# Kernel optimization log

Hardware: AMD Instinct MI355X
Metric: run time of the kernel (lower is better)

Reference implementation:

```python
"""Hybrid decoder layer with parallel head groups (Hymba-style integration).

Inputs: x (BATCH, SEQ, D_MODEL) float32 plus learned parameters (per-layer parameters
stacked over a leading DEPTH axis). 16 learned meta tokens are prepended (positions
0..15), the trunk runs over SEQ+16 positions, and the meta positions are dropped:
output (BATCH, SEQ, D_MODEL).

Per layer:
  h = h + W_out . concat[ pool_mixer(u), diff_attention(q, k, v) ],  [u|q|k|v] = RMSNorm(h) W_in
  h = h + ConvGLU(RMSNorm(h))
All mixers are causal. No positional encoding (NoPE); order comes from causal masking,
the trailing pooling windows and the causal depthwise convolution in the FFN.
"""
import math
import jax, jax.numpy as jnp
from jax import lax

D_MODEL = 1024
BATCH = 2
SEQ = 8192
DEPTH = 1

N_META = 16
MIX_WIDTH = D_MODEL
POOL_WIDTH = MIX_WIDTH // 2
POOL_WINDOWS = (2, 4, 8, 16)
POOL_GROUPS = len(POOL_WINDOWS)
POOL_GROUP_DIM = POOL_WIDTH // POOL_GROUPS
ATTN_WIDTH = MIX_WIDTH - POOL_WIDTH
N_HEADS = 4
V_DIM = ATTN_WIDTH // N_HEADS
QK_DIM = V_DIM // 2
QK_COLS = N_HEADS * 2 * QK_DIM
IN_COLS = POOL_WIDTH + 2 * QK_COLS + ATTN_WIDTH
D_FF = 2816
CONV_WIDTH = 3
Q_BLOCK = 128
EPS = 1e-6


def rmsnorm(x, g):
    xf = x.astype(jnp.float32)
    y = xf * lax.rsqrt(jnp.mean(xf * xf, axis=-1, keepdims=True) + EPS)
    return (y * g.astype(jnp.float32)).astype(x.dtype)


def causal_multiscale_pool(u):
    """u: (B, L, POOL_WIDTH). Per channel group g: trailing mean over POOL_WINDOWS[g]
    positions (cumulative-sum form, count clipped at the sequence start) minus the token.
    Returns (B, L, POOL_GROUPS, POOL_GROUP_DIM) in float32."""
    B, L, _ = u.shape
    ug = u.reshape(B, L, POOL_GROUPS, POOL_GROUP_DIM).astype(jnp.float32)
    cs = jnp.cumsum(ug, axis=1)
    t = jnp.arange(L)
    outs = []
    for g, w in enumerate(POOL_WINDOWS):
        c = cs[:, :, g]
        prev = jnp.pad(c, ((0, 0), (w, 0), (0, 0)))[:, :L]
        cnt = jnp.minimum(t + 1, w).astype(jnp.float32)[None, :, None]
        outs.append((c - prev) / cnt - ug[:, :, g])
    return jnp.stack(outs, axis=2)


def diff_attention(q, k, v, lam, lam_init, subln_g):
    """q, k: (B, L, H, 2, QK_DIM) (QK-normed); v: (B, L, H, V_DIM).
    out_h = RMSNorm((softmax(q1 k1^T/sqrt(d)) - lam * softmax(q2 k2^T/sqrt(d))) V) * (1 - lam_init),
    causal, swept over 128-query blocks. Returns (B, L, ATTN_WIDTH)."""
    B, L = q.shape[:2]
    Lp = -(-L // Q_BLOCK) * Q_BLOCK
    pad = Lp - L
    q = jnp.pad(q, ((0, 0), (0, pad), (0, 0), (0, 0), (0, 0)))
    k = jnp.pad(k, ((0, 0), (0, pad), (0, 0), (0, 0), (0, 0)))
    v = jnp.pad(v, ((0, 0), (0, pad), (0, 0), (0, 0)))
    kt = k.transpose(0, 2, 3, 1, 4)
    vt = v.transpose(0, 2, 1, 3)
    nblk = Lp // Q_BLOCK
    qb = q.reshape(B, nblk, Q_BLOCK, N_HEADS, 2, QK_DIM).transpose(1, 0, 3, 4, 2, 5)
    key_pos = jnp.arange(Lp)
    scale = QK_DIM ** -0.5

    def one_block(args):
        qblk, i = args
        s = jnp.einsum('bhcqd,bhckd->bhcqk', qblk, kt).astype(jnp.float32) * scale
        q_pos = i * Q_BLOCK + jnp.arange(Q_BLOCK)
        mask = key_pos[None, :] <= q_pos[:, None]
        s = jnp.where(mask, s, -jnp.inf)
        p = jax.nn.softmax(s, axis=-1)
        a = p[:, :, 0] - lam * p[:, :, 1]
        return jnp.einsum('bhqk,bhkd->bqhd', a.astype(vt.dtype), vt)

    o = lax.map(one_block, (qb, jnp.arange(nblk)))
    o = o.transpose(1, 0, 2, 3, 4).reshape(B, Lp, N_HEADS, V_DIM)[:, :L]
    o = rmsnorm(o, subln_g) * (1.0 - lam_init)
    return o.reshape(B, L, ATTN_WIDTH)


def conv_glu_ffn(h, w_up, conv_w, conv_b, w_down):
    """Gated MLP with a causal depthwise conv (width 3) between up-projection and activation."""
    u = h @ w_up
    L = u.shape[1]
    up = jnp.pad(u, ((0, 0), (CONV_WIDTH - 1, 0), (0, 0)))
    c = up[:, 0:L] * conv_w[0] + up[:, 1:L + 1] * conv_w[1] + up[:, 2:L + 2] * conv_w[2] + conv_b
    gate, val = jnp.split(c, 2, axis=-1)
    return (jax.nn.silu(gate) * val) @ w_down


def setup_inputs(seed: int = 0) -> dict:
    key = jax.random.key(seed)
    ks = jax.random.split(key, 20)
    f32 = jnp.float32
    nrm = lambda k, shape, s: (jax.random.normal(k, shape, f32) * s)
    Dp = DEPTH
    return {
        "x": nrm(ks[0], (BATCH, SEQ, D_MODEL), 1.0),
        "meta_tokens": nrm(ks[1], (N_META, D_MODEL), 1.0),
        "norm_mix_g": 1.0 + nrm(ks[2], (Dp, D_MODEL), 0.02),
        "w_in": nrm(ks[3], (Dp, D_MODEL, IN_COLS), D_MODEL ** -0.5),
        "w_pool": nrm(ks[4], (Dp, POOL_GROUPS, POOL_GROUP_DIM, POOL_GROUP_DIM), POOL_GROUP_DIM ** -0.5),
        "b_pool": nrm(ks[5], (Dp, POOL_GROUPS, POOL_GROUP_DIM), 0.02),
        "pool_scale": 1.0 + nrm(ks[6], (Dp, POOL_WIDTH), 0.05),
        "q_norm_g": 1.0 + nrm(ks[7], (Dp, QK_DIM), 0.02),
        "k_norm_g": 1.0 + nrm(ks[8], (Dp, QK_DIM), 0.02),
        "lambda_q1": nrm(ks[9], (Dp, QK_DIM), 0.1),
        "lambda_k1": nrm(ks[10], (Dp, QK_DIM), 0.1),
        "lambda_q2": nrm(ks[11], (Dp, QK_DIM), 0.1),
        "lambda_k2": nrm(ks[12], (Dp, QK_DIM), 0.1),
        "subln_g": 1.0 + nrm(ks[13], (Dp, V_DIM), 0.02),
        "w_out": nrm(ks[14], (Dp, MIX_WIDTH, D_MODEL), MIX_WIDTH ** -0.5),
        "norm_ffn_g": 1.0 + nrm(ks[15], (Dp, D_MODEL), 0.02),
        "w_up": nrm(ks[16], (Dp, D_MODEL, 2 * D_FF), D_MODEL ** -0.5),
        "conv_w": nrm(ks[17], (Dp, CONV_WIDTH, 2 * D_FF), 0.3) + jnp.array([0.0, 0.0, 1.0], f32)[None, :, None],
        "conv_b": nrm(ks[18], (Dp, 2 * D_FF), 0.02),
        "w_down": nrm(ks[19], (Dp, D_FF, D_MODEL), D_FF ** -0.5),
    }


def reference(x, meta_tokens, norm_mix_g, w_in, w_pool, b_pool, pool_scale, q_norm_g, k_norm_g,
              lambda_q1, lambda_k1, lambda_q2, lambda_k2, subln_g, w_out, norm_ffn_g,
              w_up, conv_w, conv_b, w_down):
    B = x.shape[0]
    meta = jnp.broadcast_to(meta_tokens[None].astype(x.dtype), (B, N_META, D_MODEL))
    h = jnp.concatenate([meta, x], axis=1)
    L = h.shape[1]
    for i in range(DEPTH):
        lam_init = 0.8 - 0.6 * math.exp(-0.3 * i)
        n = rmsnorm(h, norm_mix_g[i])
        proj = n @ w_in[i]
        u, q, k, v = jnp.split(proj, [POOL_WIDTH, POOL_WIDTH + QK_COLS, POOL_WIDTH + 2 * QK_COLS], axis=-1)
        pooled = causal_multiscale_pool(u)
        ya = jnp.einsum('blgc,gcd->blgd', pooled, w_pool[i].astype(jnp.float32)) + b_pool[i].astype(jnp.float32)
        ya = (ya.reshape(B, L, POOL_WIDTH) * pool_scale[i].astype(jnp.float32)).astype(h.dtype)
        q = rmsnorm(q.reshape(B, L, N_HEADS, 2, QK_DIM), q_norm_g[i])
        k = rmsnorm(k.reshape(B, L, N_HEADS, 2, QK_DIM), k_norm_g[i])
        v = v.reshape(B, L, N_HEADS, V_DIM)
        lam = (jnp.exp(jnp.sum(lambda_q1[i].astype(jnp.float32) * lambda_k1[i].astype(jnp.float32)))
               - jnp.exp(jnp.sum(lambda_q2[i].astype(jnp.float32) * lambda_k2[i].astype(jnp.float32)))
               + lam_init)
        yb = diff_attention(q, k, v, lam, lam_init, subln_g[i])
        mix = jnp.concatenate([ya, yb], axis=-1)
        h = h + mix @ w_out[i]
        h = h + conv_glu_ffn(rmsnorm(h, norm_ffn_g[i]), w_up[i], conv_w[i], conv_b[i], w_down[i])
    return h[:, N_META:]
```

## Files before the change

### kernel.hip

```cpp
#include <hip/hip_runtime.h>
#include <cstdio>
#include <cstdint>
namespace pg8 {
#define PG8_LAS __attribute__((address_space(3)))
typedef unsigned short bf16_t;
typedef short bf16x8 __attribute__((ext_vector_type(8)));
typedef float f32x4 __attribute__((ext_vector_type(4)));
typedef unsigned u32x4 __attribute__((ext_vector_type(4)));
constexpr int BM = 256, BK = 64, HALF = 128, HTB = HALF * BK * 2  , STAGE_BYTES = 8 * HTB, NXCD = 8, WGM = 8;

__host__ __device__ __forceinline__ int lds_byte(int r, int c) { const int st = (r >> 4) * 2 + (c >> 5), rr = r & 15, cc = c & 31, ob = rr * 64 + cc * 2; return st * 1024 + (ob ^ (((ob >> 9) & 1) << 5)); }
__host__ __device__ __forceinline__ void stage_rc(int b, int& R, int& C) { const int st = b / 1024, sb = b % 1024, swz = sb ^ (((sb >> 9) & 1) << 5); R = (st >> 1) * 16 + swz / 64; C = (st & 1) * 32 + (swz % 64) / 2; }
__host__ __device__ __forceinline__ int perm32(int rho) { const int n = rho >> 4, i = rho & 15; return 8 * (i >> 2) + 4 * n + (i & 3); }

struct Unit { int pm, pn; };
struct Gemm { const bf16_t* A; const bf16_t* Bt; int M, N, K; };

struct StaticOrder {
    int nM, nN, nwg, G, c;
    __host__ __device__ void init(int M, int N, int G_, int c_) { nM = M / BM; nN = N / BM; nwg = nM * nN; G = G_; c = c_; }
    __host__ __device__ bool next(int i, Unit& u) const {
        const long L = (long)i * G + c; if (L >= nwg) return false;
        int wgid = (int)L; { const int q = nwg / NXCD, r = nwg % NXCD, xcd = wgid % NXCD, off = wgid / NXCD; wgid = (xcd < r ? xcd * (q + 1) : r * (q + 1) + (xcd - r) * q) + off; }
        const int nig = WGM * nN, gid = wgid / nig, fm = gid * WGM, gsz = (nM - fm) < WGM ? (nM - fm) : WGM;
// ... 249 lines not shown
            PG8_LDB(B1, 1, 1); PG8_STAGE(PG8_SB(1, 0), b3, voffB);
            PG8_BAR; PG8_WAIT_L(0); PG8_MMA(0, 1, At, B1); PG8_BAR;
            PG8_LDA(At, 1, 1); PG8_STAGE(PG8_SA(1, 0), a3, voffA);
            PG8_BAR; PG8_WAIT_L(0); PG8_MMA(1, 0, At, B0); PG8_BAR; PG8_SCHED;
            PG8_STAGE(PG8_SB(1, 1), b3 + hstep, voffB);
            PG8_WAIT_V(6); PG8_BAR; PG8_MMA(1, 1, At, B1); PG8_BAR;
            }
        }
        if constexpr (ALIGN_EPI) { if (wr == 0) PG8_BAR; }
        if constexpr (!Epi::AFTER_DRAIN) { E(acc, cur, wr, wc, fr, fq); S.done(cur); }
        if (!has_next) break;
#pragma unroll
        for (int a = 0; a < 2; ++a)
#pragma unroll
            for (int b = 0; b < 2; ++b)
#pragma unroll
                for (int m = 0; m < 4; ++m)
#pragma unroll
                    for (int n = 0; n < 2; ++n) acc[a][b][m][n] = (f32x4){0.f, 0.f, 0.f, 0.f};
        cur = nxt; cA = nA; cB = nB; ++ui;
        if constexpr (ALIGN_EPI) { if (wr == 1) PG8_BAR; }
    }
    PG8_WAIT_V(0);
    if constexpr (!ALIGN_EPI) { if (wr == 0) PG8_BAR; }
    PG8_BAR;
    if constexpr (Epi::AFTER_DRAIN) { E.fused(acc, cur, wr, wc, fr, fq, lds, wid, lane); S.done(cur); }
#undef PG8_SA
#undef PG8_SB
#undef PG8_STAGE
#undef PG8_LDA
#undef PG8_LDB
#undef PG8_MMA
#undef PG8_WAIT_V
#undef PG8_WAIT_L
#undef PG8_BAR
#undef PG8_SCHED
}
}

#ifndef PG8_SP2
#define PG8_SP2 true
#endif
#ifndef PG8_ALIGN
#define PG8_ALIGN true
#endif
#include <hip/hip_bf16.h>
#include <cmath>
namespace attn_body {
using bf16=__hip_bfloat16;
using bf16x8=__attribute__((ext_vector_type(8)))short;
using s16x4=__attribute__((ext_vector_type(4)))short;
using f32x16=__attribute__((ext_vector_type(16)))float;
using u32x4=__attribute__((ext_vector_type(4)))unsigned;
constexpr int BATCH=2,NHEAD=8,SEQ=8192,D=64,PQ=512,PVV=512,PO=1024,KPADR=64,KDEAD=48;
constexpr int NW=8,QBLK=32,QB=QBLK*NW,KVBLK=64,NQB=SEQ/QB;
constexpr int ATTN_UNIT_ROWS=QB;
__device__ __forceinline__ int crow(int r,int hi){return (r&3)+8*(r>>2)+4*hi;}
#define SBAR() __builtin_amdgcn_sched_barrier(0)
__device__ __forceinline__ void cmask(f32x16&p0,f32x16&p1,int jb,int qrel,int hi){
  const float NEG=-INFINITY; int kb=64*jb+4*hi;
  #pragma unroll
  for(int r=0;r<16;++r){int kv=kb+(r&3)+8*(r>>2); if(kv>qrel)p0[r]=NEG; if(kv+32>qrel)p1[r]=NEG;}
}

constexpr int NSLOT=3, SLOTB=8192, VSLOTB=2*SLOTB;
constexpr int LDS_K=0, LDS_V=NSLOT*SLOTB, LDS_WS=LDS_V+NSLOT*VSLOTB, LDS_OST=LDS_WS+NW*64*4, LDS_BYTES=LDS_OST+NW*4096;
constexpr float C2=0.125f*1.4426950408889634f;
__device__ __forceinline__ void glds16(const void*gsrc,unsigned lds_dst){unsigned keep;
  asm volatile("s_mov_b32 %0, m0\n\ts_mov_b32 m0, %2\n\ts_nop 0\n\tglobal_load_lds_dwordx4 %1, off\n\ts_mov_b32 m0, %0":"=&s"(keep):"v"(gsrc),"s"(lds_dst):"memory");}
__device__ __forceinline__ float max3f(float a,float b,float c){float r;asm("v_max3_f32 %0, %1, %2, %3":"=v"(r):"v"(a),"v"(b),"v"(c));return r;}
__device__ __forceinline__ float max2f(float a,float b){float r;asm("v_max_f32_e32 %0, %1, %2":"=v"(r):"v"(a),"v"(b));return r;}
__device__ __forceinline__ float fadd_s(float a,float b){float r;asm("v_add_f32_e32 %0, %1, %2":"=v"(r):"v"(a),"v"(b));return r;}
__device__ __forceinline__ float fsub_s(float a,float b){float r;asm("v_sub_f32_e32 %0, %1, %2":"=v"(r):"v"(a),"v"(b));return r;}
typedef float f32x2_t __attribute__((ext_vector_type(2))); typedef __bf16 bf16x2_t __attribute__((ext_vector_type(2)));
__device__ __forceinline__ unsigned cvtpk_s(float lo,float hi){f32x2_t v={lo,hi};bf16x2_t b=__builtin_convertvector(v,bf16x2_t);return __builtin_bit_cast(unsigned,b);}
#define WAIT_BAR(N) asm volatile("s_waitcnt vmcnt(" #N ") lgkmcnt(0)\n\ts_barrier":::"memory")

__device__ __forceinline__ void qkt(f32x16&p0,f32x16&p1,const char*Kslot,const bf16x8*qr,const f32x16&negm,int r32,int hi){
  const char*kb=Kslot+hi*1024+r32*16;
  #pragma unroll
  for(int d0=0;d0<4;++d0){
    const bf16x8 b0=*reinterpret_cast<const bf16x8*>(kb+d0*2048);
    const bf16x8 b1=*reinterpret_cast<const bf16x8*>(kb+d0*2048+512);
    if(d0==0){p0=__builtin_amdgcn_mfma_f32_32x32x16_bf16(b0,qr[0],negm,0,0,0);p1=__builtin_amdgcn_mfma_f32_32x32x16_bf16(b1,qr[0],negm,0,0,0);}
    else{p0=__builtin_amdgcn_mfma_f32_32x32x16_bf16(b0,qr[d0],p0,0,0,0);p1=__builtin_amdgcn_mfma_f32_32x32x16_bf16(b1,qr[d0],p1,0,0,0);}}
}
typedef __attribute__((address_space(3))) const char* lds_cptr;
typedef short v4i16_t __attribute__((ext_vector_type(4)));
__device__ __forceinline__ void kload8(bf16x8*kf,lds_cptr kp){
  kf[0]=*(const __attribute__((address_space(3))) bf16x8*)(kp);      kf[1]=*(const __attribute__((address_space(3))) bf16x8*)(kp+512);
  kf[2]=*(const __attribute__((address_space(3))) bf16x8*)(kp+2048); kf[3]=*(const __attribute__((address_space(3))) bf16x8*)(kp+2560);
  kf[4]=*(const __attribute__((address_space(3))) bf16x8*)(kp+4096); kf[5]=*(const __attribute__((address_space(3))) bf16x8*)(kp+4608);
  kf[6]=*(const __attribute__((address_space(3))) bf16x8*)(kp+6144); kf[7]=*(const __attribute__((address_space(3))) bf16x8*)(kp+6656);
}
__device__ __forceinline__ void kload2(bf16x8*kf,lds_cptr kp,int j){ kf[2*j]=*(const __attribute__((address_space(3))) bf16x8*)(kp+j*2048); kf[2*j+1]=*(const __attribute__((address_space(3))) bf16x8*)(kp+j*2048+512); }
__device__ __forceinline__ s16x4 vtr(lds_cptr p){ return __builtin_bit_cast(s16x4,__builtin_amdgcn_ds_read_tr16_b64_v4i16((__attribute__((address_space(3))) v4i16_t*)p)); }
__device__ __forceinline__ float rowmax(const f32x16&p0,const f32x16&p1){
  float a=max3f(p0[0],p0[1],p1[0]),b=max3f(p0[2],p0[3],p1[1]);a=max3f(a,p1[2],p1[3]);
  #pragma unroll
  for(int r=4;r<16;r+=4){a=max3f(a,p0[r],p0[r+1]);b=max3f(b,p0[r+2],p0[r+3]);a=max3f(a,p1[r],p1[r+1]);b=max3f(b,p1[r+2],p1[r+3]);}
  const float m=max2f(a,b);
  auto rr=__builtin_amdgcn_permlane32_swap(__float_as_uint(m),__float_as_uint(m),false,false);
  return max2f(__uint_as_float(rr[0]),__uint_as_float(rr[1]));
}
__device__ __forceinline__ void pv(f32x16*o,int vb,bf16x8 pa0,bf16x8 pa1,bf16x8 pa2,bf16x8 pa3){
  #pragma unroll
  for(int d0=0;d0<4;++d0){s16x4 lo[4],hi[4];
// ... 79 lines not shown
    const lds_cptr vp_=vp0+2*sl_prev; \
    VRDH(0,0,0); SBAR(); float sacc=(P0[0]+P0[1]); \
    GAPA(C0=MFMA_(kf[0],qr[0],zero16,0,0,0), P0[2],P0[3],P0[4],P0[5],     pw0[0]=PKW(P0,0), pw0[1]=PKW(P0,2), pw0); \
    VRDH(1,1,0); SBAR(); GAPA(C1=MFMA_(kf[1],qr[0],zero16,0,0,0), P0[6],P0[7],P0[8],P0[9],     pw0[2]=PKW(P0,4), pw0[3]=PKW(P0,6), pw0); \
    VRDH(2,0,1); SBAR(); GAPA(C0=MFMA_(kf[2],qr[1],C0,0,0,0),   P0[10],P0[11],P0[12],P0[13], pw1[0]=PKW(P0,8), pw1[1]=PKW(P0,10), pw1); \
    VRDH(3,1,1); SBAR(); GAPA(C1=MFMA_(kf[3],qr[1],C1,0,0,0),   P0[14],P0[15],P1[0],P1[1],   pw1[2]=PKW(P0,12),pw1[3]=PKW(P0,14), pw1); \
    GAPA(C0=MFMA_(kf[4],qr[2],C0,0,0,0),   P1[2],P1[3],P1[4],P1[5],     pw2[0]=PKW(P1,0), pw2[1]=PKW(P1,2), pw2); \
    GAPA(C1=MFMA_(kf[5],qr[2],C1,0,0,0),   P1[6],P1[7],P1[8],P1[9],     pw2[2]=PKW(P1,4), pw2[3]=PKW(P1,6), pw2); \
    GAPA(C0=MFMA_(kf[6],qr[3],C0,0,0,0),   P1[10],P1[11],P1[12],P1[13], pw3[0]=PKW(P1,8), pw3[1]=PKW(P1,10), pw3); \
    GAPA(C1=MFMA_(kf[7],qr[3],C1,0,0,0),   P1[14],P1[15],0.f,0.f,       pw3[2]=PKW(P1,12),pw3[3]=PKW(P1,14), pw3); \
    l_reg+=sacc; \
    if(GK){DMA_K((t)+3,sl_cur);} if(GV){DMA_V((t)+1,sl_next);} \
    _Pragma("unroll") for(int r=0;r<16;++r){C0[r]-=mhat;C1[r]-=mhat;}   \
    CMASK(C0,C1,t); \
    { float a=MX3(C0[0],C0[1],C1[0]),b=MX3(C0[2],C0[3],C1[1]); a=MX3(a,C1[2],C1[3]); \
      _Pragma("unroll") for(int r=4;r<16;r+=4){a=MX3(a,C0[r],C0[r+1]);b=MX3(b,C0[r+2],C0[r+3]);a=MX3(a,C1[r],C1[r+1]);b=MX3(b,C1[r+2],C1[r+3]);} \
      float rm=__builtin_fmaxf(a,b); { auto rr=__builtin_amdgcn_permlane32_swap(__float_as_uint(rm),__float_as_uint(rm),false,false); rm=__builtin_fmaxf(__uint_as_float(rr[0]),__uint_as_float(rr[1])); } \
      resc=false; \
      if(__builtin_expect(__any(rm>(float)THRL),0)){ const float dl=__builtin_fmaxf(rm,0.f); mhat+=dl; \
        _Pragma("unroll") for(int r=0;r<16;++r){C0[r]-=dl;C1[r]-=dl;} \
        const float f=__builtin_amdgcn_exp2f(-dl); l_reg*=f; if(hi==0)wsf[r32]=f; resc=true; } } \
    SBAR(); \
    GAPB2(PVM(0,0,0), C0,0);  VRDH(0,0,2); SBAR(); \
    GAPB2(PVM(1,0,1), C0,2);  VRDH(1,1,2); SBAR(); \
    GAPB2(PVM(0,1,2), C0,4);  VRDH(2,0,3); SBAR(); \
    GAPB2(PVM(1,1,3), C0,6);  VRDH(3,1,3); SBAR(); \
    KRD(GL,0); GAPB2(PVM(0,2,0), C0,8);  VRDH(0,2,0); SBAR(); \
    GAPB2(PVM(1,2,1), C0,10); VRDH(1,3,0); SBAR(); \
    KRD(GL,1); GAPB2(PVM(0,3,2), C0,12); VRDH(2,2,1); SBAR(); \
    GAPB2(PVM(1,3,3), C0,14); VRDH(3,3,1); SBAR(); \
    KRD(GL,2); GAPB2(PVM(2,0,0), C1,0);  VRDH(0,2,2); SBAR(); \
    GAPB2(PVM(3,0,1), C1,2);  VRDH(1,3,2); SBAR(); \
    KRD(GL,3); GAPB2(PVM(2,1,2), C1,4);  VRDH(2,2,3); SBAR(); \
    GAPB2(PVM(3,1,3), C1,6);  VRDH(3,3,3); SBAR(); \
    GAPB2(PVM(2,2,0), C1,8); \
    GAPB2(PVM(3,2,1), C1,10); \
    GAPB2(PVM(2,3,2), C1,12); \
    GAPB2(PVM(3,3,3), C1,14); \
    }while(0)
  int t=1;
  #undef CMASK
  #define CMASK(P0,P1,t) do{}while(0)
  for(;t+5<NT;t+=2){
    STEP(pB0,pB1,pA0,pA1,t,true,true,true);     WAIT_BAR(3); RESC(); ROT();
    STEP(pA0,pA1,pB0,pB1,t+1,true,true,true);   WAIT_BAR(3); RESC(); ROT();
  }
  #undef CMASK
  #define CMASK(P0,P1,t) do{int jb_=(t)-(NT-4); if(jb_>=0)cmask(P0,P1,jb_,qrel,hi);}while(0)
  #define ENDW(tt) do{ if((tt)+3<NT){WAIT_BAR(3);} else if((tt)+2<NT){WAIT_BAR(2);} else {WAIT_BAR(0);} }while(0)
  for(;t+1<NT;t+=2){
    STEP(pB0,pB1,pA0,pA1,t,(t+3<NT),(t+1<NT),(t+1<NT));       ENDW(t);   RESC(); ROT();
    STEP(pA0,pA1,pB0,pB1,t+1,(t+4<NT),(t+2<NT),(t+2<NT));     ENDW(t+1); RESC(); ROT();
  }
  { float sacc=pA0[0]+pA0[1]; _Pragma("unroll") for(int r=2;r<16;++r)sacc+=pA0[r]; _Pragma("unroll") for(int r=0;r<16;++r)sacc+=pA1[r]; l_reg+=sacc;
    pw0=(u32x4){PKW(pA0,0),PKW(pA0,2),PKW(pA0,4),PKW(pA0,6)};pw1=(u32x4){PKW(pA0,8),PKW(pA0,10),PKW(pA0,12),PKW(pA0,14)};pw2=(u32x4){PKW(pA1,0),PKW(pA1,2),PKW(pA1,4),PKW(pA1,6)};pw3=(u32x4){PKW(pA1,8),PKW(pA1,10),PKW(pA1,12),PKW(pA1,14)};
    SBAR(); pv(o,vb0+2*sl_prev,PAF(0),PAF(1),PAF(2),PAF(3)); }
  #undef PKW
  #undef PAF
  #undef VFR
  #undef PIN
  #undef MX3
  #undef GAPA
  #undef GAPB
  #undef GAPB2
  #undef PVM
  #undef MFMA_
  #undef VRDH
  #undef EX
  #undef KRD
  #undef STEP
  #undef ENDW
  {auto rr=__builtin_amdgcn_permlane32_swap(__float_as_uint(l_reg),__float_as_uint(l_reg),false,false);l_reg=__uint_as_float(rr[0])+__uint_as_float(rr[1]);}
  l_reg-=(float)KDEAD*__builtin_amdgcn_exp2f(-mhat);
  if(hi==0)wsf[32+r32]=l_reg;asm volatile("s_waitcnt lgkmcnt(0)":::"memory");
  float rli[16];
  #pragma unroll
  for(int r=0;r<16;++r)rli[r]=__builtin_amdgcn_rcpf(wsf[32+crow(r,hi)]);
  const __amdgpu_buffer_rsrc_t orsrc=__builtin_amdgcn_make_buffer_rsrc(O,0,(int)(2u*SEQ*PO*2u),0x00020000);
  { int le=threadIdx.x&63; asm volatile("":"+v"(le)); const int lane=le; int sbase=4*(le>>5)*64+(le&31);
    bf16*stg=(bf16*)(shm+LDS_OST)+wid*2048;
    #pragma unroll
    for(int ps=0;ps<2;++ps){
      #pragma unroll
      for(int r=0;r<16;++r){
        #pragma unroll
        for(int d0=0;d0<2;++d0)stg[sbase+((r&3)+8*(r>>2))*64+d0*32]=__float2bfloat16(o[2*ps+d0][r]*rli[r]);}
      asm volatile("s_waitcnt lgkmcnt(0)":::"memory");
      #pragma unroll
      for(int i=0;i<4;++i){const int row=i*8+(lane>>3),ch=lane&7; const u32x4 v=*(const u32x4*)(stg+row*64+ch*8); __builtin_amdgcn_raw_buffer_store_b128(v,orsrc,(unsigned)(((rowbase+q0+wid*QBLK+row)*PO+ho+ps*64+ch*8)*2),0,16);}
      asm volatile("s_waitcnt lgkmcnt(0)":::"memory"); } }
  asm volatile("s_waitcnt lgkmcnt(0)\n\ts_barrier":::"memory");
  #undef DMA_K
  #undef DMA_V
  #undef CMASK
  #undef START
  #undef RESC
  #undef ROT
}
constexpr int ATTN_LDS_BYTES=LDS_BYTES;
struct AttnTensors { const bf16* Q; const bf16* K; const bf16* V; bf16* O; };
struct AttnUnit { int bh; int qb; };
struct StaticOrder {
  int vcu;
  __device__ __forceinline__ explicit StaticOrder(int grid,int block):vcu((block%8)*(grid/8)+block/8){}
  __device__ __forceinline__ bool next(int i,AttnUnit&u)const{ if(i>=2)return false; const int s=vcu&15; u.bh=vcu>>4; u.qb=(i==0)?s:31-s; return true; }
  __device__ __forceinline__ void a_ready(const AttnUnit&)const{}
  __device__ __forceinline__ void done(const AttnUnit&)const{}
};
template<class Sched,int THRL=8> __device__ __forceinline__ void attn_phase(char*lds,const AttnTensors&T,const Sched&S){
  AttnUnit u;
  for(int i=0;S.next(i,u);++i){ S.a_ready(u); attn_unit<THRL>(u.bh/NHEAD,u.bh%NHEAD,u.qb,T.Q,T.K,T.V,T.O,lds); S.done(u); }
}
#undef SBAR
#undef WAIT_BAR
}
#include <hip/hip_cooperative_groups.h>
namespace cg = cooperative_groups;
constexpr int NWAVES = 8;
constexpr int T = 8192, D = 1024, NMETA = 16, MR = 2 * T  , MA = MR + NMETA  ;
constexpr int NIN = 2048, DFF = 2816, NUP = 2 * DFF;
constexpr int KPAD = 64, TP = T + KPAD;
constexpr float EPS = 1e-6f;
constexpr float LAM_INIT = 0.2f;
constexpr size_t MiB = 1u << 20;
constexpr size_t WS_WIN = 2 * MiB, WS_WO = 6 * MiB, WS_WUP = 8 * MiB, WS_WDN = 19 * MiB;
constexpr size_t WS_BPART = 25 * MiB, WS_BEFF = WS_BPART + 65536, WS_H1M = WS_BEFF + 4096, WS_UM = WS_H1M + 65536;
constexpr size_t WS_SSQ = 26 * MiB, WS_LSE = 27 * MiB;
constexpr size_t WS_XN = 28 * MiB;
constexpr size_t WS_MIX = 60 * MiB;
constexpr size_t WS_HRAW = 93 * MiB;
constexpr size_t WS_U = 116 * MiB, SPLIT_STRIDE_B = 17 * MiB;
constexpr size_t WS_Q = WS_U + SPLIT_STRIDE_B, WS_K = WS_Q + SPLIT_STRIDE_B, WS_V = WS_K + SPLIT_STRIDE_B;
constexpr size_t WS_O = 184 * MiB;
constexpr size_t WS_ACT = 116 * MiB;
constexpr size_t WS_END = 216 * MiB;
static_assert(WS_UM + 16 * NUP * 4 <= WS_SSQ && WS_HRAW + (size_t)256 * 4 * NUP * 4 <= WS_U && WS_ACT + (size_t)MR * DFF * 2 <= WS_END && WS_MIX + (size_t)MA * D * 2 <= WS_HRAW && (size_t)2 * TP * 512 * 2 <= SPLIT_STRIDE_B, "ws map");
constexpr int LDS_BYTES = 147456, RING_OFF = 0;

#define LAS __attribute__((address_space(3)))
typedef unsigned short bf16;
typedef unsigned v4u __attribute__((ext_vector_type(4)));
typedef float f32x4 __attribute__((ext_vector_type(4)));
typedef short bf16x8 __attribute__((ext_vector_type(8)));
__device__ __forceinline__ unsigned f2bf(float f) { unsigned u = __builtin_bit_cast(unsigned, f); return (u + 0x7fffu + ((u >> 16) & 1u)) >> 16; }
__device__ __forceinline__ unsigned pk2(float lo, float hi) { return f2bf(lo) | (f2bf(hi) << 16); }
__device__ __forceinline__ float bflo(unsigned w) { return __builtin_bit_cast(float, w << 16); }
__device__ __forceinline__ float bfhi(unsigned w) { return __builtin_bit_cast(float, w & 0xffff0000u); }
__device__ __forceinline__ void unpack8(const v4u w, float (&f)[8]) { f[0] = bflo(w.x); f[1] = bfhi(w.x); f[2] = bflo(w.y); f[3] = bfhi(w.y); f[4] = bflo(w.z); f[5] = bfhi(w.z); f[6] = bflo(w.w); f[7] = bfhi(w.w); }
__device__ __forceinline__ float wave_sum(float v) {
#pragma unroll
    for (int o = 1; o < 64; o <<= 1) v += __shfl_xor(v, o);
    return v;
}
typedef __attribute__((address_space(1))) unsigned gu32;
#define XB_TMO      128
#define XB_XCNT(j)  (256  + 64 * (j))
#define XB_XSUB(j)  (1280 + 64 * (j))
#define XB_XGEN(j)  (2304 + 64 * (j))
#define XB_TOP      3328
#define XB_TOPGEN   3392
#define XCD_BAR_WORDS 3456
#define XB_SPIN_CAP (1u << 18)

__device__ __forceinline__ unsigned xb_ld(unsigned* p)              { return __hip_atomic_load(p, __ATOMIC_RELAXED, __HIP_MEMORY_SCOPE_AGENT); }
__device__ __forceinline__ unsigned xb_add(unsigned* p, unsigned v) { return __hip_atomic_fetch_add(p, v, __ATOMIC_RELAXED, __HIP_MEMORY_SCOPE_AGENT); }
__device__ __forceinline__ unsigned xb_xcc_id() { return (unsigned)__builtin_amdgcn_s_getreg((3 << 11) | 20) & 0xFu; }
#define XB_SPIN(cond, bar) do { unsigned _sp = 0; while (cond) { __builtin_amdgcn_s_sleep(1); \
    if ((++_sp & 255u) == 0u) { if (xb_ld(&(bar)[XB_TMO])) break; if (_sp > XB_SPIN_CAP) { atomicAdd(&(bar)[XB_TMO], 1u); break; } } } } while (0)

struct XcdBarrier {
    unsigned* bar; unsigned x;
    volatile LAS unsigned* st;
};

__device__ __forceinline__ XcdBarrier xcd_barrier_post(unsigned* bar, volatile LAS unsigned* st) {
    XcdBarrier b; b.bar = bar; b.x = xb_xcc_id(); b.st = st;
    if (threadIdx.x == 0) (void)xb_add(&bar[XB_XCNT(b.x)], 1u);
    return b;
}
// ... 83 lines not shown
            epi(t, st, n0); }
        __syncthreads(); }
}

#ifndef REP_SYNC
#define REP_SYNC 1
#endif
#ifndef REP_P0
#define REP_P0 1
#endif
#ifndef REP_P1
#define REP_P1 1
#endif
#ifndef REP_P2
#define REP_P2 1
#endif
#ifndef REP_P2H
#define REP_P2H 1
#endif
#ifndef REP_P3
#define REP_P3 1
#endif
#ifndef REP_P4
#define REP_P4 1
#endif
#ifndef REP_P4H
#define REP_P4H 1
#endif
#ifndef REP_P5
#define REP_P5 1
#endif
#define GRID_SYNC() do { _Pragma("unroll 1") for (int rs_ = 0; rs_ < REP_SYNC; ++rs_) { XcdBarrier b_; b_.bar = (unsigned*)(args.ws + WS_BAR); b_.x = xb_xcc_id(); b_.st = (volatile LAS unsigned*)((LAS unsigned char*)lds + MISC_OFF) + 8; xcd_barrier(b_); } } while (0)
#define PHASE_IDS() unsigned char* ws = args.ws; int tid = threadIdx.x; asm volatile("" : "+v"(tid)); const int lane = tid & 63, wave = __builtin_amdgcn_readfirstlane(tid >> 6); \
    int bx = blockIdx.x; asm volatile("" : "+s"(bx)); const int G = 256, vcu = (bx % 8) * (G / 8) + bx / 8, gw = vcu * NWAVES + wave, NGW = G * NWAVES; (void)lane; (void)gw; (void)NGW; (void)ws
__global__ void __launch_bounds__(NWAVES * 64, 2) hymba_fwd(Args args) {
    extern __shared__ __attribute__((aligned(16))) unsigned char lds[];
    cg::grid_group grid = cg::this_grid();
    LAS unsigned char* ldsl = (LAS unsigned char*)lds;
    {
        if (threadIdx.x < 32) ((volatile LAS unsigned*)(ldsl + MISC_OFF))[threadIdx.x] = 0u;
        __syncthreads();
        (void)xcd_barrier_post((unsigned*)(args.ws + WS_BAR), (volatile LAS unsigned*)(ldsl + MISC_OFF) + 8);
        if (args.out == nullptr) grid.sync();
    }

#pragma unroll 1
    for (int rep_ = 0; rep_ < REP_P0; ++rep_) {
        PHASE_IDS();
        bf16* Win_t = (bf16*)(ws + WS_WIN); bf16* Wo_t = (bf16*)(ws + WS_WO); bf16* Wup_t = (bf16*)(ws + WS_WUP); bf16* Wdn_t = (bf16*)(ws + WS_WDN); float* BPART = (float*)(ws + WS_BPART); bf16* XN = (bf16*)(ws + WS_XN); const float* x = args.in[I_X];
        LAS float* scr = (LAS float*)(ldsl + RING_OFF + wave * 16384);
        constexpr int I_IN = (D / 64) * (NIN / 32), I_O = (512 / 64) * (D / 32), I_UP = (D / 64) * (NUP / 32), I_DN = 0;
        constexpr int I_FOLD = 4 * 16 * 16, I_BP = 16 * 16, NITEMS = I_FOLD + I_IN + I_O + I_UP + I_DN + I_BP;
        const float* gm = args.in[I_GMIX];
        for (int m = gw; m < MR; m += 2 * NGW) {
            const f32x4* xa = (const f32x4*)(x + (size_t)m * D) + lane; const f32x4* xb = (const f32x4*)(x + (size_t)(m + NGW) * D) + lane; f32x4 va[4], vb[4]; float sa = 0.f, sb = 0.f;
#pragma unroll
            for (int j = 0; j < 4; ++j) { va[j] = __builtin_nontemporal_load(xa + 64 * j); vb[j] = __builtin_nontemporal_load(xb + 64 * j); }
#pragma unroll
            for (int j = 0; j < 4; ++j) { sa += (va[j].x * va[j].x + va[j].y * va[j].y) + (va[j].z * va[j].z + va[j].w * va[j].w); sb += (vb[j].x * vb[j].x + vb[j].y * vb[j].y) + (vb[j].z * vb[j].z + vb[j].w * vb[j].w); }
#pragma unroll
            for (int o = 1; o < 64; o <<= 1) { sa += __shfl_xor(sa, o); sb += __shfl_xor(sb, o); }
            const float ra = 1.0f / sqrtf(sa * (1.0f / D) + EPS), rb = 1.0f / sqrtf(sb * (1.0f / D) + EPS);
            unsigned long long* oa = (unsigned long long*)(XN + (size_t)m * D) + lane; unsigned long long* ob = (unsigned long long*)(XN + (size_t)(m + NGW) * D) + lane;
#pragma unroll
            for (int j = 0; j < 4; ++j) { const f32x4 gg = ((const f32x4*)gm)[lane + 64 * j]; const f32x4 ya = va[j] * ra * gg, yb = vb[j] * rb * gg;
                oa[64 * j] = (unsigned long long)pk2(ya.x, ya.y) | ((unsigned long long)pk2(ya.z, ya.w) << 32); ob[64 * j] = (unsigned long long)pk2(yb.x, yb.y) | ((unsigned long long)pk2(yb.z, yb.w) << 32); }
        }
            for (int c = bx * (NWAVES * 64) + tid; c < 2 * 2 * (KPAD - NMETA) * 64; c += G * NWAVES * 64) {
            const int ch = c & 63, row = (c >> 6) % (KPAD - NMETA), bb = ((c >> 6) / (KPAD - NMETA)) & 1, which = (c >> 6) / (2 * (KPAD - NMETA));
            *(v4u*)((bf16*)(ws + (which ? WS_V : WS_K)) + (size_t)(bb * TP + row) * 512 + ch * 8) = (v4u){0u, 0u, 0u, 0u}; }
        for (int it = wave * G + vcu; it < NITEMS; it += NGW) {
            int r = it;
            if (r < I_FOLD) {
                const int g = r >> 8, cc = (r >> 4) & 15, nb = r & 15, n = nb * 64 + lane, c0 = cc * 8;
                const float* Wp = args.in[I_WPOOL] + (size_t)(g * 128 + c0) * 128; const float* ps = args.in[I_PSCALE] + g * 128; const float* Wo = args.in[I_WOUT] + (size_t)(g * 128) * D + n;
                float a8[8] = {0.f, 0.f, 0.f, 0.f, 0.f, 0.f, 0.f, 0.f};
#pragma unroll 32
                for (int d = 0; d < 128; ++d) { const float w = Wo[(size_t)d * D] * ps[d];
#pragma unroll
                    for (int i = 0; i < 8; ++i) a8[i] += Wp[i * 128 + d] * w; }
                v4u o; o.x = pk2(a8[0], a8[1]); o.y = pk2(a8[2], a8[3]); o.z = pk2(a8[4], a8[5]); o.w = pk2(a8[6], a8[7]);
                *(v4u*)(Wo_t + (size_t)n * D + g * 128 + c0) = o; continue; }
            r -= I_FOLD;
            if (r < I_IN) { const int nblk = NIN / 32, kb = r / nblk, nb = r % nblk, n0 = 32 * nb;
                const int drow = (n0 >= 512 && n0 < 1536) ? (n0 & ~255) + 128 * ((n0 >> 5) & 1) + 32 * ((n0 & 255) >> 6) : n0;
                transpose_item(args.in[I_WIN], NIN, 64 * kb, n0, Win_t, D, drow, 64 * kb, scr, lane); continue; }
            r -= I_IN;
            if (r < I_O) { const int nblk = D / 32, kb = r / nblk, nb = r % nblk; transpose_item(args.in[I_WOUT], D, 512 + 64 * kb, 32 * nb, Wo_t, D, 32 * nb, 512 + 64 * kb, scr, lane); continue; }
            r -= I_O;
            if (r < I_UP) { const int nblk = NUP / 32, kb = r / nblk, nb = r % nblk, n0 = 32 * nb; const int j = n0 < DFF ? n0 : n0 - DFF; const int drow = (j >> 7) * 256 + (j & 127) + (n0 < DFF ? 0 : 128);
                transpose_item(args.in[I_WUP], NUP, 64 * kb, n0, Wup_t, D, drow, 64 * kb, scr, lane, args.in[I_GFFN]); continue; }
            r -= I_UP;
            {
                const int kc = r >> 4, nb = r & 15, n = nb * 64 + lane; float a = 0.f;
#pragma unroll
                for (int k = kc * 32; k < kc * 32 + 32; ++k) a += args.in[I_BPOOL][k] * args.in[I_PSCALE][k] * args.in[I_WOUT][(size_t)k * D + n];
                BPART[kc * D + n] = a; }
        }
}
    GRID_SYNC();

#pragma unroll 1
    for (int rep_ = 0; rep_ < REP_P1; ++rep_) {
        PHASE_IDS();
        bf16* Win_t = (bf16*)(ws + WS_WIN); bf16* XN = (bf16*)(ws + WS_XN); bf16* UB = (bf16*)(ws + WS_U); const float* meta = args.in[I_META];
        if (bx == 255) { const float* BPART = (const float*)(ws + WS_BPART); float* BEFF = (float*)(ws + WS_BEFF);
            for (int n = tid; n < D; n += NWAVES * 64) { float a = 0.f;
#pragma unroll
                for (int kc = 0; kc < 16; ++kc) a += BPART[kc * D + n]; BEFF[n] = a; } }
        if (bx < NIN / 64) {
            LAS float* scr = (LAS float*)(ldsl + RING_OFF);
            const int grp = bx, tsec = grp >> 3, j = wave >> 1, r = lane & 15, q = lane >> 4;
            const bool qk = (tsec == 1 || tsec == 2);
            const int brow = qk ? ((grp * 64) & ~255) + 32 * (grp & 3) + (j & 1) * 16 + (j >> 1) * 128 : grp * 64 + 16 * j;
            f32x4 acc = {0.f, 0.f, 0.f, 0.f}; float ss = 0.f; const float* gain = args.in[I_GMIX];
#pragma unroll 4
            for (int k0 = (wave & 1) * 512; k0 < (wave & 1) * 512 + 512; k0 += 32) { const int kk = k0 + 8 * q;
                f32x4 x0 = *(const f32x4*)(meta + (size_t)r * D + kk), x1 = *(const f32x4*)(meta + (size_t)r * D + kk + 4);
                ss += (x0[0] * x0[0] + x0[1] * x0[1]) + (x0[2] * x0[2] + x0[3] * x0[3]) + (x1[0] * x1[0] + x1[1] * x1[1]) + (x1[2] * x1[2] + x1[3] * x1[3]);
                x0 = x0 * *(const f32x4*)(gain + kk); x1 = x1 * *(const f32x4*)(gain + kk + 4);
                v4u w; w.x = pk2(x0[0], x0[1]); w.y = pk2(x0[2], x0[3]); w.z = pk2(x1[0], x1[1]); w.w = pk2(x1[2], x1[3]);
                const bf16x8 b = *(const bf16x8*)(Win_t + (size_t)(brow + r) * D + kk);
                acc = __builtin_amdgcn_mfma_f32_16x16x32_bf16(__builtin_bit_cast(bf16x8, w), b, acc, 0, 0, 0); }
            ss += __shfl_xor(ss, 16); ss += __shfl_xor(ss, 32);
            { LAS float* p = scr + (wave * 64 + lane) * 5; p[0] = acc[0]; p[1] = acc[1]; p[2] = acc[2]; p[3] = acc[3]; p[4] = ss; }
            __syncthreads();
            if (wave == 0) {
                const float rstd = 1.0f / sqrtf((scr[lane * 5 + 4] + scr[(64 + lane) * 5 + 4]) * (1.0f / D) + EPS);
                float rsr[4];
#pragma unroll
                for (int jj = 0; jj < 4; ++jj) rsr[jj] = __shfl(rstd, 4 * q + jj);
                float val[4][4], s2[4] = {0.f, 0.f, 0.f, 0.f};
#pragma unroll
                for (int tj = 0; tj < 4; ++tj)
#pragma unroll
                    for (int jj = 0; jj < 4; ++jj) { const float v = (scr[((2 * tj) * 64 + lane) * 5 + jj] + scr[((2 * tj + 1) * 64 + lane) * 5 + jj]) * rsr[jj]; val[tj][jj] = v; s2[jj] += v * v; }
                const float* gp = (tsec == 1) ? args.in[I_QG] : args.in[I_KG]; const float sc = (tsec == 1) ? attn_body::C2 : 1.0f;
                bf16* base = (bf16*)(ws + WS_U + (size_t)tsec * SPLIT_STRIDE_B);
#pragma unroll
                for (int jj = 0; jj < 4; ++jj) { float rn = 1.0f;
                    if (qk) { float t2 = s2[jj]; t2 += __shfl_xor(t2, 1); t2 += __shfl_xor(t2, 2); t2 += __shfl_xor(t2, 4); t2 += __shfl_xor(t2, 8); rn = sc / sqrtf(t2 * (1.0f / 64.0f) + EPS); }
                    const int row = 4 * q + jj;
#pragma unroll
                    for (int tj = 0; tj < 4; ++tj) { const int c64 = 16 * tj + r, cc = (grp & 7) * 64 + c64; const bf16 v = (bf16)f2bf(val[tj][jj] * rn * (qk ? gp[c64] : 1.0f));
                        if (tsec < 2) base[(size_t)(MR + row) * 512 + cc] = v; else { base[(size_t)(KPAD - NMETA + row) * 512 + cc] = v; base[(size_t)(TP + KPAD - NMETA + row) * 512 + cc] = v; } } }
            }
            __syncthreads();
        }
        pg8::Gemm g{XN, Win_t, MR, NIN, D}; pg8::StaticOrder S; S.init(MR, NIN, G, bx);
        pg8::EpiQKV E{UB, SPLIT_STRIDE_B / 2, KPAD, args.in[I_QG], args.in[I_KG], attn_body::C2};
        pg8::gemm_phase<pg8::EpiQKV, pg8::StaticOrder, PG8_ALIGN, PG8_SP2>(ldsl + RING_OFF, g, S, E);
    }
    GRID_SYNC();


#pragma unroll 1
    for (int rep_ = 0; rep_ < REP_P2; ++rep_) {
        PHASE_IDS();
        bf16* QB_ = (bf16*)(ws + WS_Q); bf16* KB = (bf16*)(ws + WS_K); bf16* VB = (bf16*)(ws + WS_V); bf16* OB = (bf16*)(ws + WS_O); float* LSE = (float*)(ws + WS_LSE);
        const attn_body::AttnTensors AT{(const attn_body::bf16*)QB_, (const attn_body::bf16*)KB, (const attn_body::bf16*)VB, (attn_body::bf16*)OB};
        const attn_body::StaticOrder S(G, bx);
        attn_body::attn_phase<attn_body::StaticOrder>((char*)lds + RING_OFF, AT, S);
    }
    GRID_SYNC();

#pragma unroll 1
    for (int rep_ = 0; rep_ < REP_P2H; ++rep_) {
        PHASE_IDS();
        bf16* UB = (bf16*)(ws + WS_U); bf16* QB_ = (bf16*)(ws + WS_Q); bf16* KB = (bf16*)(ws + WS_K); bf16* VB = (bf16*)(ws + WS_V); bf16* OB = (bf16*)(ws + WS_O); float* LSE = (float*)(ws + WS_LSE); bf16* MIX = (bf16*)(ws + WS_MIX);
        LAS float* Km = (LAS float*)(ldsl); LAS float* Vm = Km + 16 * 516;
        for (int c = tid; c < 2 * 16 * 64; c += NWAVES * 64) { const int which = c >> 10, j = (c >> 6) & 15, ch = c & 63;
            const v4u w = *(const v4u*)((which ? VB : KB) + (size_t)(KPAD - NMETA + j) * 512 + ch * 8); float f[8]; unpack8(w, f);
            LAS float* d = (which ? Vm : Km) + j * 516 + ch * 8; *(LAS f32x4*)d = (f32x4){f[0], f[1], f[2], f[3]}; *(LAS f32x4*)(d + 4) = (f32x4){f[4], f[5], f[6], f[7]}; }
        __syncthreads();
        float lam;
        { const float a = wave_sum(args.in[I_LQ1][lane] * args.in[I_LK1][lane]), b = wave_sum(args.in[I_LQ2][lane] * args.in[I_LK2][lane]); lam = expf(a) - expf(b) + LAM_INIT; }
        const int h = lane >> 4, i = lane & 15;
        float sg[8];
#pragma unroll
        for (int e = 0; e < 8; ++e) sg[e] = args.in[I_SUBG][8 * i + e] * (1.0f - LAM_INIT);
        const __amdgpu_buffer_rsrc_t mixr = __builtin_amdgcn_make_buffer_rsrc(MIX, 0, (int)((unsigned)MA * D * 2u), 0x00020000);
// ... 163 lines not shown
```

Measured before the change: 722.9 us.

## Precompute normalized meta rows and peel final attention step with wider key padding

The meta-token projection now reads pre-normalized bf16 meta rows from a workspace buffer produced in an earlier phase. All 16 A/B fragments are loaded up front before issuing the MFMAs, instead of recomputing the RMS norm and gain inside a serial load-then-MFMA loop. The attention key padding grows from 64 to 128 rows (dead keys 48 to 112), and the final KV step is peeled out as an explicit STEP with PV on the current slot. This changes the tail schedule of the attention loop. The wider padding adds extra masked work per query block and must stay consistent with every producer of the K/V buffers.

```diff
diff --git a/kernel.hip b/kernel.hip
--- a/kernel.hip
+++ b/kernel.hip
@@ -325,7 +325,7 @@
 using s16x4=__attribute__((ext_vector_type(4)))short;
 using f32x16=__attribute__((ext_vector_type(16)))float;
 using u32x4=__attribute__((ext_vector_type(4)))unsigned;
-constexpr int BATCH=2,NHEAD=8,SEQ=8192,D=64,PQ=512,PVV=512,PO=1024,KPADR=64,KDEAD=48;
+constexpr int BATCH=2,NHEAD=8,SEQ=8192,D=64,PQ=512,PVV=512,PO=1024,KPADR=128,KDEAD=112;
 constexpr int NW=8,QBLK=32,QB=QBLK*NW,KVBLK=64,NQB=SEQ/QB;
 constexpr int ATTN_UNIT_ROWS=QB;
 __device__ __forceinline__ int crow(int r,int hi){return (r&3)+8*(r>>2)+4*hi;}
@@ -511,9 +511,10 @@
     STEP(pB0,pB1,pA0,pA1,t,(t+3<NT),(t+1<NT),(t+1<NT));       ENDW(t);   RESC(); ROT();
     STEP(pA0,pA1,pB0,pB1,t+1,(t+4<NT),(t+2<NT),(t+2<NT));     ENDW(t+1); RESC(); ROT();
   }
-  { float sacc=pA0[0]+pA0[1]; _Pragma("unroll") for(int r=2;r<16;++r)sacc+=pA0[r]; _Pragma("unroll") for(int r=0;r<16;++r)sacc+=pA1[r]; l_reg+=sacc;
-    pw0=(u32x4){PKW(pA0,0),PKW(pA0,2),PKW(pA0,4),PKW(pA0,6)};pw1=(u32x4){PKW(pA0,8),PKW(pA0,10),PKW(pA0,12),PKW(pA0,14)};pw2=(u32x4){PKW(pA1,0),PKW(pA1,2),PKW(pA1,4),PKW(pA1,6)};pw3=(u32x4){PKW(pA1,8),PKW(pA1,10),PKW(pA1,12),PKW(pA1,14)};
-    SBAR(); pv(o,vb0+2*sl_prev,PAF(0),PAF(1),PAF(2),PAF(3)); }
+  STEP(pB0,pB1,pA0,pA1,NT-1,false,false,false); RESC();
+  { float sacc=pB0[0]+pB0[1]; _Pragma("unroll") for(int r=2;r<16;++r)sacc+=pB0[r]; _Pragma("unroll") for(int r=0;r<16;++r)sacc+=pB1[r]; l_reg+=sacc;
+    pw0=(u32x4){PKW(pB0,0),PKW(pB0,2),PKW(pB0,4),PKW(pB0,6)};pw1=(u32x4){PKW(pB0,8),PKW(pB0,10),PKW(pB0,12),PKW(pB0,14)};pw2=(u32x4){PKW(pB1,0),PKW(pB1,2),PKW(pB1,4),PKW(pB1,6)};pw3=(u32x4){PKW(pB1,8),PKW(pB1,10),PKW(pB1,12),PKW(pB1,14)};
+    SBAR(); pv(o,vb0+2*sl_cur,PAF(0),PAF(1),PAF(2),PAF(3)); }
   #undef PKW
   #undef PAF
   #undef VFR
@@ -578,12 +579,13 @@
 constexpr int NWAVES = 8;
 constexpr int T = 8192, D = 1024, NMETA = 16, MR = 2 * T  , MA = MR + NMETA  ;
 constexpr int NIN = 2048, DFF = 2816, NUP = 2 * DFF;
-constexpr int KPAD = 64, TP = T + KPAD;
+constexpr int KPAD = 128, TP = T + KPAD;
 constexpr float EPS = 1e-6f;
 constexpr float LAM_INIT = 0.2f;
 constexpr size_t MiB = 1u << 20;
 constexpr size_t WS_WIN = 2 * MiB, WS_WO = 6 * MiB, WS_WUP = 8 * MiB, WS_WDN = 19 * MiB;
 constexpr size_t WS_BPART = 25 * MiB, WS_BEFF = WS_BPART + 65536, WS_H1M = WS_BEFF + 4096, WS_UM = WS_H1M + 65536;
+constexpr size_t WS_XNM = 25 * MiB + 512 * 1024;
 constexpr size_t WS_SSQ = 26 * MiB, WS_LSE = 27 * MiB;
 constexpr size_t WS_XN = 28 * MiB;
 constexpr size_t WS_MIX = 60 * MiB;
@@ -773,6 +775,14 @@
         constexpr int I_IN = (D / 64) * (NIN / 32), I_O = (512 / 64) * (D / 32), I_UP = (D / 64) * (NUP / 32), I_DN = 0;
         constexpr int I_FOLD = 4 * 16 * 16, I_BP = 16 * 16, NITEMS = I_FOLD + I_IN + I_O + I_UP + I_DN + I_BP;
         const float* gm = args.in[I_GMIX];
+        if (gw < NMETA) {
+            const f32x4* xr = (const f32x4*)(args.in[I_META] + (size_t)gw * D) + lane; f32x4 v[4]; float sm = 0.f;
+#pragma unroll
+            for (int j = 0; j < 4; ++j) { v[j] = xr[64 * j]; sm += (v[j].x * v[j].x + v[j].y * v[j].y) + (v[j].z * v[j].z + v[j].w * v[j].w); }
+            const float rm = 1.0f / sqrtf(wave_sum(sm) * (1.0f / D) + EPS); unsigned long long* om = (unsigned long long*)((bf16*)(ws + WS_XNM) + (size_t)gw * D) + lane;
+#pragma unroll
+            for (int j = 0; j < 4; ++j) { const f32x4 gg = ((const f32x4*)gm)[lane + 64 * j]; const f32x4 y = v[j] * rm * gg; om[64 * j] = (unsigned long long)pk2(y.x, y.y) | ((unsigned long long)pk2(y.z, y.w) << 32); }
+        }
         for (int m = gw; m < MR; m += 2 * NGW) {
             const f32x4* xa = (const f32x4*)(x + (size_t)m * D) + lane; const f32x4* xb = (const f32x4*)(x + (size_t)(m + NGW) * D) + lane; f32x4 va[4], vb[4]; float sa = 0.f, sb = 0.f;
 #pragma unroll
@@ -834,20 +844,19 @@
             const int grp = bx, tsec = grp >> 3, j = wave >> 1, r = lane & 15, q = lane >> 4;
             const bool qk = (tsec == 1 || tsec == 2);
             const int brow = qk ? ((grp * 64) & ~255) + 32 * (grp & 3) + (j & 1) * 16 + (j >> 1) * 128 : grp * 64 + 16 * j;
-            f32x4 acc = {0.f, 0.f, 0.f, 0.f}; float ss = 0.f; const float* gain = args.in[I_GMIX];
-#pragma unroll 4
-            for (int k0 = (wave & 1) * 512; k0 < (wave & 1) * 512 + 512; k0 += 32) { const int kk = k0 + 8 * q;
-                f32x4 x0 = *(const f32x4*)(meta + (size_t)r * D + kk), x1 = *(const f32x4*)(meta + (size_t)r * D + kk + 4);
-                ss += (x0[0] * x0[0] + x0[1] * x0[1]) + (x0[2] * x0[2] + x0[3] * x0[3]) + (x1[0] * x1[0] + x1[1] * x1[1]) + (x1[2] * x1[2] + x1[3] * x1[3]);
-                x0 = x0 * *(const f32x4*)(gain + kk); x1 = x1 * *(const f32x4*)(gain + kk + 4);
-                v4u w; w.x = pk2(x0[0], x0[1]); w.y = pk2(x0[2], x0[3]); w.z = pk2(x1[0], x1[1]); w.w = pk2(x1[2], x1[3]);
-                const bf16x8 b = *(const bf16x8*)(Win_t + (size_t)(brow + r) * D + kk);
-                acc = __builtin_amdgcn_mfma_f32_16x16x32_bf16(__builtin_bit_cast(bf16x8, w), b, acc, 0, 0, 0); }
+            f32x4 acc = {0.f, 0.f, 0.f, 0.f}; float ss = 0.f; const bf16* xnm = (const bf16*)(ws + WS_XNM);
+            {
+                bf16x8 av[16], bw[16]; const int kb = (wave & 1) * 512 + 8 * q;
+#pragma unroll
+                for (int it = 0; it < 16; ++it) { av[it] = *(const bf16x8*)(xnm + (size_t)r * D + kb + 32 * it); bw[it] = *(const bf16x8*)(Win_t + (size_t)(brow + r) * D + kb + 32 * it); }
+#pragma unroll
+                for (int it = 0; it < 16; ++it) acc = __builtin_amdgcn_mfma_f32_16x16x32_bf16(av[it], bw[it], acc, 0, 0, 0);
+            }
             ss += __shfl_xor(ss, 16); ss += __shfl_xor(ss, 32);
             { LAS float* p = scr + (wave * 64 + lane) * 5; p[0] = acc[0]; p[1] = acc[1]; p[2] = acc[2]; p[3] = acc[3]; p[4] = ss; }
             __syncthreads();
             if (wave == 0) {
-                const float rstd = 1.0f / sqrtf((scr[lane * 5 + 4] + scr[(64 + lane) * 5 + 4]) * (1.0f / D) + EPS);
+                const float rstd = 1.0f;
                 float rsr[4];
 #pragma unroll
                 for (int jj = 0; jj < 4; ++jj) rsr[jj] = __shfl(rstd, 4 * q + jj);
```

Result: no change. 716.8 us (-0.8%).
